# Kernel optimization log

Measured on AMD Instinct MI355X. Metric: run time of the kernel, lower is better.

## Reference

```python
"""Hybrid autoregressive decoder trunk: 4 pre-norm residual layers.

Even layers: one combined input projection feeds two parallel head groups,
  A = multi-head latent attention (low-rank compressed q and kv, decoupled rotary key),
  B = LongNet-style dilated sliding-window attention (mixture of (window, dilation)
      patterns merged by softmax denominators, ALiBi bias);
  their head outputs are concatenated into one output projection.
Odd layers: C = sliding-window grouped-query attention (window 128) with learned
  per-head attention sinks and ALiBi bias, in banded blocks.
Every layer is followed by a dense SwiGLU FFN. One final RMSNorm.

Input  x: (BATCH, SEQ, D_MODEL) float32
Output  : (BATCH, SEQ, D_MODEL)
"""
import math
import jax, jax.numpy as jnp
from jax import lax

D_MODEL = 1024
BATCH = 1
SEQ = 16384
DEPTH = 4

EPS = 1e-6
BLOCK = 128

MLA_HEADS = 8
MLA_Q_LORA = 256
MLA_KV_LORA = 128
MLA_NOPE = 64
MLA_ROPE = 32
MLA_V = 64
ROPE_BASE = 10000.0

DIL_HEADS = 8
DIL_HEAD_DIM = 64
DIL_PATTERNS = ((128, 1), (512, 4), (2048, 16))

SWA_Q_HEADS = 16
SWA_KV_HEADS = 2
SWA_HEAD_DIM = 64
SWA_WINDOW = 128

D_FF = -(-8 * D_MODEL // (3 * 256)) * 256

N_EVEN = (DEPTH + 1) // 2
N_ODD = DEPTH // 2

MIX_IN_A = MLA_Q_LORA + MLA_KV_LORA + MLA_ROPE
MIX_IN_B = 3 * DIL_HEADS * DIL_HEAD_DIM
MIX_IN = MIX_IN_A + MIX_IN_B
MIX_OUT = MLA_HEADS * MLA_V + DIL_HEADS * DIL_HEAD_DIM
MLA_QK = MLA_NOPE + MLA_ROPE
SWA_QKV = (SWA_Q_HEADS + 2 * SWA_KV_HEADS) * SWA_HEAD_DIM
SWA_OUT = SWA_Q_HEADS * SWA_HEAD_DIM


def _rmsnorm(x, g):
    xf = x.astype(jnp.float32)
    y = xf * lax.rsqrt(jnp.mean(xf * xf, axis=-1, keepdims=True) + EPS)
    return (y * g.astype(jnp.float32)).astype(x.dtype)


def _alibi_slopes(n):
    return jnp.exp2(-8.0 * jnp.arange(1, n + 1, dtype=jnp.float32) / n)


def _rope_tables(seq, dim):
    pos = jnp.arange(seq, dtype=jnp.float32)
    inv_freq = ROPE_BASE ** (-jnp.arange(0, dim, 2, dtype=jnp.float32) / dim)
    ang = pos[:, None] * inv_freq[None, :]
    return jnp.cos(ang), jnp.sin(ang)


def _rope(x, cos, sin):
    half = x.shape[-1] // 2
    x1, x2 = x[..., :half], x[..., half:]
    c = cos.astype(x.dtype)
    s = sin.astype(x.dtype)
    return jnp.concatenate([x1 * c - x2 * s, x2 * c + x1 * s], axis=-1)


def _to_blocks(t):
    b, s, h, d = t.shape
    return t.reshape(b, s // BLOCK, BLOCK, h, d).transpose(1, 0, 2, 3, 4)


def _from_blocks(t):
    nb, b, blk, h, d = t.shape
    return t.transpose(1, 0, 2, 3, 4).reshape(b, nb * blk, h * d)


def _mla_causal_attention(q, k, v):
    S = q.shape[1]
    nb = S // BLOCK
    scale = 1.0 / math.sqrt(q.shape[-1])
    kpos = jnp.arange(S)

    def one(args):
        qi, bi = args
        s = jnp.einsum('bqhd,bshd->bhqs', qi, k).astype(jnp.float32) * scale
        qpos = bi * BLOCK + jnp.arange(BLOCK)
        s = jnp.where((kpos[None, :] <= qpos[:, None])[None, None], s, -jnp.inf)
        p = jax.nn.softmax(s, axis=-1)
        return jnp.einsum('bhqs,bshd->bqhd', p.astype(v.dtype), v)

    out = lax.map(one, (_to_blocks(q), jnp.arange(nb)))
    return _from_blocks(out)


def _dilated_attention(q, k, v, slopes):
    S = q.shape[1]
    nb = S // BLOCK
    scale = 1.0 / math.sqrt(q.shape[-1])

    def one(args):
        qi, bi = args
        qpos = bi * BLOCK + jnp.arange(BLOCK)
        outs, lses = [], []
        for window, dil in DIL_PATTERNS:
            offs = dil * jnp.arange(window // dil + 1)
            kpos = qpos[:, None] - offs[None, :]
            valid = kpos >= 0
            idx = jnp.maximum(kpos, 0)
            kg = jnp.take(k, idx, axis=1)
            vg = jnp.take(v, idx, axis=1)
            s = jnp.einsum('bqhd,bqjhd->bhqj', qi, kg).astype(jnp.float32) * scale
            s = s - slopes[:, None, None] * offs.astype(jnp.float32)[None, None, :]
            s = jnp.where(valid[None, None], s, -jnp.inf)
            lse = jax.nn.logsumexp(s, axis=-1)
            p = jnp.exp(s - lse[..., None])
            outs.append(jnp.einsum('bhqj,bqjhd->bqhd', p.astype(v.dtype), vg))
            lses.append(lse)
        w = jax.nn.softmax(jnp.stack(lses, axis=0), axis=0)
        w = w.transpose(0, 1, 3, 2)[..., None].astype(v.dtype)
        return jnp.sum(w * jnp.stack(outs, axis=0), axis=0)

    out = lax.map(one, (_to_blocks(q), jnp.arange(nb)))
    return _from_blocks(out)


def _swa_sink_attention(q, k, v, sinks, slopes):
    B_, S, Hq, dh = q.shape
    Hkv = k.shape[2]
    G = Hq // Hkv
    nb = S // BLOCK
    scale = 1.0 / math.sqrt(dh)
    qb = q.reshape(B_, nb, BLOCK, Hkv, G, dh)

    def band(t):
        cur = t.reshape(B_, nb, BLOCK, Hkv, dh)
        prev = jnp.pad(t, ((0, 0), (BLOCK, 0), (0, 0), (0, 0)))[:, :S].reshape(B_, nb, BLOCK, Hkv, dh)
        return jnp.concatenate([prev, cur], axis=2)

    kb, vb = band(k), band(v)
    qi = jnp.arange(BLOCK)
    kj = jnp.arange(2 * BLOCK)
    dist = qi[:, None] + BLOCK - kj[None, :]
    kpos = jnp.arange(nb)[:, None] * BLOCK - BLOCK + kj[None, :]
    valid = ((dist >= 0) & (dist < SWA_WINDOW))[None] & (kpos >= 0)[:, None, :]
    s = jnp.einsum('bnqkgd,bnjkd->bnkgqj', qb, kb).astype(jnp.float32) * scale
    s = s - slopes.reshape(Hkv, G)[:, :, None, None] * dist.astype(jnp.float32)
    s = jnp.where(valid[None, :, None, None], s, -jnp.inf)
    sink = jnp.broadcast_to(sinks.astype(jnp.float32).reshape(1, 1, Hkv, G, 1, 1), s.shape[:-1] + (1,))
    p = jax.nn.softmax(jnp.concatenate([s, sink], axis=-1), axis=-1)[..., :-1]
    o = jnp.einsum('bnkgqj,bnjkd->bnqkgd', p.astype(v.dtype), vb)
    return o.reshape(B_, S, Hq * dh)


def _even_mixer(h, w_in, g_q, g_kv, w_uq, w_ukv, w_out, cos, sin, dil_slopes):
    B_, S, _ = h.shape
    proj = h @ w_in
    o1 = MLA_Q_LORA
    o2 = o1 + MLA_KV_LORA
    o3 = o2 + MLA_ROPE
    nd = DIL_HEADS * DIL_HEAD_DIM
    c_q, c_kv, k_r = proj[..., :o1], proj[..., o1:o2], proj[..., o2:o3]
    qB = proj[..., o3:o3 + nd].reshape(B_, S, DIL_HEADS, DIL_HEAD_DIM)
    kB = proj[..., o3 + nd:o3 + 2 * nd].reshape(B_, S, DIL_HEADS, DIL_HEAD_DIM)
    vB = proj[..., o3 + 2 * nd:o3 + 3 * nd].reshape(B_, S, DIL_HEADS, DIL_HEAD_DIM)
    qA = (_rmsnorm(c_q, g_q) @ w_uq).reshape(B_, S, MLA_HEADS, MLA_QK)
    q_nope, q_rope = qA[..., :MLA_NOPE], qA[..., MLA_NOPE:]
    q_rope = _rope(q_rope, cos[None, :, None, :], sin[None, :, None, :])
    kv = (_rmsnorm(c_kv, g_kv) @ w_ukv).reshape(B_, S, MLA_HEADS, MLA_NOPE + MLA_V)
    k_nope, vA = kv[..., :MLA_NOPE], kv[..., MLA_NOPE:]
    k_rope = _rope(k_r, cos[None], sin[None])
    k_rope = jnp.broadcast_to(k_rope[:, :, None, :], (B_, S, MLA_HEADS, MLA_ROPE))
    oA = _mla_causal_attention(jnp.concatenate([q_nope, q_rope], axis=-1),
                               jnp.concatenate([k_nope, k_rope], axis=-1), vA)
    oB = _dilated_attention(qB, kB, vB, dil_slopes)
    return jnp.concatenate([oA, oB], axis=-1) @ w_out


def _odd_mixer(h, w_qkv, sinks, w_out, swa_slopes):
    B_, S, _ = h.shape
    qkv = h @ w_qkv
    nq = SWA_Q_HEADS * SWA_HEAD_DIM
    nk = SWA_KV_HEADS * SWA_HEAD_DIM
    q = qkv[..., :nq].reshape(B_, S, SWA_Q_HEADS, SWA_HEAD_DIM)
    k = qkv[..., nq:nq + nk].reshape(B_, S, SWA_KV_HEADS, SWA_HEAD_DIM)
    v = qkv[..., nq + nk:].reshape(B_, S, SWA_KV_HEADS, SWA_HEAD_DIM)
    return _swa_sink_attention(q, k, v, sinks, swa_slopes) @ w_out


def _swiglu(h, w_gate_up, w_down):
    gu = h @ w_gate_up
    gate, up = gu[..., :D_FF], gu[..., D_FF:]
    return (jax.nn.silu(gate) * up) @ w_down


def setup_inputs(seed: int = 0) -> dict:
    key = jax.random.key(seed)
    ks = jax.random.split(key, 16)
    f32 = jnp.float32

    def w(k, shape, fan_in):
        return jax.random.normal(k, shape, f32) * (fan_in ** -0.5)

    def gain(k, shape):
        return 1.0 + 0.05 * jax.random.normal(k, shape, f32)

    return {
        "x": jax.random.normal(ks[0], (BATCH, SEQ, D_MODEL), f32),
        "attn_norm": gain(ks[1], (DEPTH, D_MODEL)),
        "ffn_norm": gain(ks[2], (DEPTH, D_MODEL)),
        "final_norm": gain(ks[3], (D_MODEL,)),
        "e_w_in": w(ks[4], (N_EVEN, D_MODEL, MIX_IN), D_MODEL),
        "e_q_norm": gain(ks[5], (N_EVEN, MLA_Q_LORA)),
        "e_kv_norm": gain(ks[6], (N_EVEN, MLA_KV_LORA)),
        "e_w_uq": w(ks[7], (N_EVEN, MLA_Q_LORA, MLA_HEADS * MLA_QK), MLA_Q_LORA),
        "e_w_ukv": w(ks[8], (N_EVEN, MLA_KV_LORA, MLA_HEADS * (MLA_NOPE + MLA_V)), MLA_KV_LORA),
        "e_w_out": w(ks[9], (N_EVEN, MIX_OUT, D_MODEL), MIX_OUT),
        "o_w_qkv": w(ks[10], (N_ODD, D_MODEL, SWA_QKV), D_MODEL),
        "o_sinks": jax.random.normal(ks[11], (N_ODD, SWA_Q_HEADS), f32),
        "o_w_out": w(ks[12], (N_ODD, SWA_OUT, D_MODEL), SWA_OUT),
        "f_w_gate_up": w(ks[13], (DEPTH, D_MODEL, 2 * D_FF), D_MODEL),
        "f_w_down": w(ks[14], (DEPTH, D_FF, D_MODEL), D_FF),
    }


def reference(x, attn_norm, ffn_norm, final_norm, e_w_in, e_q_norm, e_kv_norm, e_w_uq,
              e_w_ukv, e_w_out, o_w_qkv, o_sinks, o_w_out, f_w_gate_up, f_w_down):
    S = x.shape[1]
    cos, sin = _rope_tables(S, MLA_ROPE)
    dil_slopes = _alibi_slopes(DIL_HEADS)
    swa_slopes = _alibi_slopes(SWA_Q_HEADS)
    h = x
    for layer in range(DEPTH):
        i = layer // 2
        hn = _rmsnorm(h, attn_norm[layer])
        if layer % 2 == 0:
            mix = _even_mixer(hn, e_w_in[i], e_q_norm[i], e_kv_norm[i], e_w_uq[i],
                              e_w_ukv[i], e_w_out[i], cos, sin, dil_slopes)
        else:
            mix = _odd_mixer(hn, o_w_qkv[i], o_sinks[i], o_w_out[i], swa_slopes)
        h = h + mix
        h = h + _swiglu(_rmsnorm(h, ffn_norm[layer]), f_w_gate_up[layer], f_w_down[layer])
    return _rmsnorm(h, final_norm)
```

## Files before the change

kernel.hip:

```cpp
#include <hip/hip_runtime.h>
#include <hip/hip_cooperative_groups.h>
#include <cstdio>
#include <cstdint>
namespace cg = cooperative_groups;
namespace pg8 {
#define PG8_LAS __attribute__((address_space(3)))
typedef unsigned short bf16_t;
typedef short bf16x8 __attribute__((ext_vector_type(8)));
typedef float f32x4 __attribute__((ext_vector_type(4)));
typedef unsigned u32x4 __attribute__((ext_vector_type(4)));
constexpr int BM = 256, BK = 64, HALF = 128, HTB = HALF * BK * 2  , STAGE_BYTES = 8 * HTB, NXCD = 8, WGM = 8;

__host__ __device__ __forceinline__ int lds_byte(int r, int c) { const int st = (r >> 4) * 2 + (c >> 5), rr = r & 15, cc = c & 31, ob = rr * 64 + cc * 2; return st * 1024 + (ob ^ (((ob >> 9) & 1) << 5)); }
__host__ __device__ __forceinline__ void stage_rc(int b, int& R, int& C) { const int st = b / 1024, sb = b % 1024, swz = sb ^ (((sb >> 9) & 1) << 5); R = (st >> 1) * 16 + swz / 64; C = (st & 1) * 32 + (swz % 64) / 2; }
__host__ __device__ __forceinline__ int perm32(int rho) { const int n = rho >> 4, i = rho & 15; return 8 * (i >> 2) + 4 * n + (i & 3); }

struct Unit { int pm, pn; };
struct Gemm { const bf16_t* A; const bf16_t* Bt; int M, N, K; };

struct StaticOrder {
    int nM, nN, nwg, G, c;
    __host__ __device__ void init(int M, int N, int G_, int c_) { nM = M / BM; nN = N / BM; nwg = nM * nN; G = G_; c = c_; }
    __host__ __device__ bool next(int i, Unit& u) const {
        const long L = (long)i * G + c; if (L >= nwg) return false;
// ... 467 lines not shown
#pragma unroll
    for (int q = 0; q < 2; ++q)
      pw[2 * kb + q] = (u32x4){cvtpk_s(p[kb][8 * q], p[kb][8 * q + 1]), cvtpk_s(p[kb][8 * q + 2], p[kb][8 * q + 3]), cvtpk_s(p[kb][8 * q + 4], p[kb][8 * q + 5]), cvtpk_s(p[kb][8 * q + 6], p[kb][8 * q + 7])};
#pragma unroll
  for (int kc = 0; kc < 4; ++kc) {
    const bf16x8 vf0 = (bf16x8){vl0[kc][0], vl0[kc][1], vl0[kc][2], vl0[kc][3], vh0[kc][0], vh0[kc][1], vh0[kc][2], vh0[kc][3]};
    const bf16x8 vf1 = (bf16x8){vl1[kc][0], vl1[kc][1], vl1[kc][2], vl1[kc][3], vh1[kc][0], vh1[kc][1], vh1[kc][2], vh1[kc][3]};
    const bf16x8 pb = __builtin_bit_cast(bf16x8, pw[kc]);
    st.o0 = __builtin_amdgcn_mfma_f32_32x32x16_bf16(vf0, pb, st.o0, 0, 0, 0);
    st.o1 = __builtin_amdgcn_mfma_f32_32x32x16_bf16(vf1, pb, st.o1, 0, 0, 0);
    vl0[kc] = vtr(vb + (kc + 4) * 1024); vh0[kc] = vtr(vb + (kc + 4) * 1024 + 512); vl1[kc] = vtr(vb + vdh + (kc + 4) * 1024); vh1[kc] = vtr(vb + vdh + (kc + 4) * 1024 + 512);
  }
#pragma unroll
  for (int kc = 0; kc < 4; ++kc) {
    const bf16x8 vf0 = (bf16x8){vl0[kc][0], vl0[kc][1], vl0[kc][2], vl0[kc][3], vh0[kc][0], vh0[kc][1], vh0[kc][2], vh0[kc][3]};
    const bf16x8 vf1 = (bf16x8){vl1[kc][0], vl1[kc][1], vl1[kc][2], vl1[kc][3], vh1[kc][0], vh1[kc][1], vh1[kc][2], vh1[kc][3]};
    const bf16x8 pb = __builtin_bit_cast(bf16x8, pw[kc + 4]);
    st.o0 = __builtin_amdgcn_mfma_f32_32x32x16_bf16(vf0, pb, st.o0, 0, 0, 0);
    st.o1 = __builtin_amdgcn_mfma_f32_32x32x16_bf16(vf1, pb, st.o1, 0, 0, 0);
  }
}

__device__ __forceinline__ void attn_store(const SoftState& st, float l, bf16_t* Orow, int hi) {
  const float inv = 1.f / l;
#pragma unroll
  for (int g = 0; g < 4; ++g) {
    u32x2 w0, w1;
    w0.x = cvtpk_s(st.o0[4 * g] * inv, st.o0[4 * g + 1] * inv); w0.y = cvtpk_s(st.o0[4 * g + 2] * inv, st.o0[4 * g + 3] * inv);
    w1.x = cvtpk_s(st.o1[4 * g] * inv, st.o1[4 * g + 1] * inv); w1.y = cvtpk_s(st.o1[4 * g + 2] * inv, st.o1[4 * g + 3] * inv);
    *(u32x2*)(Orow + 8 * g + 4 * hi) = w0; *(u32x2*)(Orow + 32 + 8 * g + 4 * hi) = w1;
  }
}

constexpr int WK_RS = 144, WK_BYTES = 384 * WK_RS, WV_OFF = WK_BYTES, WV_DH = 384 * 64;
__device__ __forceinline__ void win_loadg(u32x4 (&kr)[6], u32x4 (&vr)[6], const bf16_t* Kg, int kpitch, const bf16_t* Vg, int vpitch, int r, int d, int b, int tid) {
#pragma unroll
  for (int i = 0; i < 6; ++i) { const int idx = tid + 512 * i, row = idx >> 3, ch = idx & 7; int j = 256 * b - 128 + row; j = j < 0 ? 0 : j; const size_t pos = (size_t)(r + d * j);
    kr[i] = *(const u32x4*)(Kg + pos * kpitch + ch * 8); vr[i] = *(const u32x4*)(Vg + pos * vpitch + ch * 8); }
}
__device__ __forceinline__ void win_stores(LAS unsigned char* lds, const u32x4 (&kr)[6], const u32x4 (&vr)[6], int tid) {
#pragma unroll
  for (int i = 0; i < 6; ++i) { const int idx = tid + 512 * i, row = idx >> 3, ch = idx & 7;
    *(LAS u32x4*)(lds + row * WK_RS + ch * 16) = kr[i]; *(LAS u32x4*)(lds + WV_OFF + (ch >> 2) * WV_DH + row * 64 + (ch & 3) * 16) = vr[i]; }
}
__device__ __forceinline__ void win_loadq(bf16x8 (&qf)[4], const bf16_t* Qg, int qpitch, int r, int d, int b, int wid, int lane) {
  const size_t pos = (size_t)(r + d * (256 * b + 32 * wid + (lane & 31)));
#pragma unroll
  for (int c = 0; c < 4; ++c) qf[c] = *(const bf16x8*)(Qg + pos * qpitch + 16 * c + 8 * (lane >> 5));
}
template <int MODE, bool SINK>
__device__ __forceinline__ void win_compute(LAS const unsigned char* lds, const bf16x8 (&qf)[4], bf16_t* Og, int opitch, float* lse, int lsepitch, int r, int d, int b, float slope2d, float sink2, int wid, int lane) {
  const int r32 = lane & 31, hi = lane >> 5;
  const size_t pos = (size_t)(r + d * (256 * b + 32 * wid + r32));
  SoftState st; soft_init(st);
  const int t0 = wid >> 1;
#pragma unroll 1
  for (int tt = 0; tt < 3; ++tt) { const int t = t0 + tt;
    if (256 * b - 128 + 64 * t + 63 < 0) continue;
    const int a0 = 32 * wid + r32 + 128 - 64 * t - 4 * hi, a1 = 256 * b - 128 + 64 * t + 4 * hi;
    attn_subtile<64, MODE>(st, qf, (LAS const char*)lds + 64 * t * WK_RS, WK_RS, (LAS const char*)lds + WV_OFF + 64 * t * 64, WV_DH, lane, tt != 1, a0, a1, slope2d);
  }
  float l = st.l + __shfl_xor(st.l, 32);
  if (SINK) l += ex2(sink2 - st.m);
  attn_store(st, l, Og + pos * opitch, hi);
  if (lse != nullptr && hi == 0) lse[pos * lsepitch] = st.m + __builtin_amdgcn_logf(l);
}

constexpr int MK_RS = 208, MK_BYTES = 128 * MK_RS, MV_DH = 128 * 64, MBUF = MK_BYTES + 2 * MV_DH;
template <int PM = 0>
__device__ __forceinline__ void mla_unit(LAS unsigned char* lds, const bf16_t* qA, const bf16_t* kA, const bf16_t* vA, bf16_t* ocat, int h, int qb, int tid, int wid, int lane) {
  const int r32 = lane & 31, hi = lane >> 5;
  const int q0 = 256 * qb, NT = 2 * qb + 2;
  const bf16_t* Kg = kA + h * 96; const bf16_t* Vg = vA + h * 64;
  const size_t pos = (size_t)(q0 + 32 * wid + r32);
  bf16x8 qf[6];
#pragma unroll
  for (int c = 0; c < 6; ++c) qf[c] = *(const bf16x8*)(qA + pos * 768 + h * 96 + 16 * c + 8 * hi);
  int kgo[4], vgo[2];
#pragma unroll
  for (int i = 0; i < 4; ++i) { const int c13 = 64 * (wid + 8 * i) + lane, row = c13 / 13; int ch = c13 - row * 13; ch = ch > 11 ? 11 : ch; kgo[i] = (row * 768 + ch * 8) * 2; }
#pragma unroll
  for (int i = 0; i < 2; ++i) { const int cv = 64 * (wid + 8 * i) + lane, dh = cv >> 9, row = (cv & 511) >> 2, c4 = cv & 3; vgo[i] = (row * 512 + (dh * 4 + c4) * 8) * 2; }
#define MLA_DMA(t, bufi) do { const char* kt_ = (const char*)(Kg + (size_t)(128 * (t)) * 768); const char* vt_ = (const char*)(Vg + (size_t)(128 * (t)) * 512); \
    _Pragma("unroll") for (int i = 0; i < 3; ++i) __builtin_amdgcn_global_load_lds((const unsigned*)(kt_ + kgo[i]), (LAS unsigned*)(lds + (bufi) * MBUF + (wid + 8 * i) * 1024), 16, 0, 0); \
    if (wid < 2) __builtin_amdgcn_global_load_lds((const unsigned*)(kt_ + kgo[3]), (LAS unsigned*)(lds + (bufi) * MBUF + (wid + 24) * 1024), 16, 0, 0); \
    _Pragma("unroll") for (int i = 0; i < 2; ++i) __builtin_amdgcn_global_load_lds((const unsigned*)(vt_ + vgo[i]), (LAS unsigned*)(lds + (bufi) * MBUF + MK_BYTES + (wid + 8 * i) * 1024), 16, 0, 0); } while (0)
  SoftState st; soft_init(st);
  MLA_DMA(0, 0);
  __syncthreads();
  const int qlo = q0 + 32 * wid;
#pragma unroll 1
  for (int t = 0; t < NT; ++t) {
    const int buf = t & 1;
    if (t + 1 < NT) MLA_DMA(t + 1, buf ^ 1);
    if (t < 2 * qb) {
      attn_tile128(st, qf, (LAS const char*)lds + buf * MBUF, MK_RS, (LAS const char*)lds + buf * MBUF + MK_BYTES, MV_DH, lane);
    } else {
#pragma unroll 1
      for (int sub = 0; sub < 2; ++sub) {
        const int kbase = 128 * t + 64 * sub;
        if (kbase > qlo + 31) continue;
        const bool need_mask = (kbase + 63 > qlo);
        const int a0 = (qlo + r32) - (kbase + 4 * hi);
        attn_subtile<96, 1, PM>(st, qf, (LAS const char*)lds + buf * MBUF + 64 * sub * MK_RS, MK_RS, (LAS const char*)lds + buf * MBUF + MK_BYTES + 64 * sub * 64, MV_DH, lane, need_mask, a0, 0, 0.f);
      }
    }
    __syncthreads();
  }
#undef MLA_DMA
  const float l = st.l + __shfl_xor(st.l, 32);
  attn_store(st, l, ocat + pos * 1024 + h * 64, hi);
}

__device__ __forceinline__ unsigned f2bf(float f) { unsigned u = __builtin_bit_cast(unsigned, f); return (u + 0x7fffu + ((u >> 16) & 1u)) >> 16; }
__device__ __forceinline__ unsigned pk2(float lo, float hi) { return f2bf(lo) | (f2bf(hi) << 16); }
__device__ __forceinline__ float wave_sum(float v) {
#pragma unroll
  for (int o = 1; o < 64; o <<= 1) v += __shfl_xor(v, o);
  return v;
}
template <class F>
__device__ __forceinline__ void tr_item(const float* W, int K, int Nsrc, const float* gk, bf16_t* WT, int Ndst, LAS float* scr, int item, int lane, F srccol) {
  (void)scr;
  const int nblk = Ndst / 64, kb = item / nblk, nb = item - kb * nblk, k0 = 64 * kb, n = 64 * nb + lane;
  const int sc = srccol(n);
  const float* src = W + (size_t)k0 * Nsrc + (sc >= 0 ? sc : 0);
  bf16_t* dst = WT + (size_t)n * K + k0;
#pragma unroll 1
  for (int c0 = 0; c0 < 8; c0 += 4) {
    float v[4][8];
#pragma unroll
    for (int cc = 0; cc < 4; ++cc)
#pragma unroll
      for (int e = 0; e < 8; ++e) v[cc][e] = __builtin_nontemporal_load(src + (size_t)(8 * (c0 + cc) + e) * Nsrc);
#pragma unroll
    for (int cc = 0; cc < 4; ++cc) {
      if (gk) {
#pragma unroll
        for (int e = 0; e < 8; ++e) v[cc][e] *= gk[k0 + 8 * (c0 + cc) + e];
      }
      if (sc < 0) {
#pragma unroll
        for (int e = 0; e < 8; ++e) v[cc][e] = 0.f;
      }
      u32x4 o; o.x = pk2(v[cc][0], v[cc][1]); o.y = pk2(v[cc][2], v[cc][3]); o.z = pk2(v[cc][4], v[cc][5]); o.w = pk2(v[cc][6], v[cc][7]);
      *(u32x4*)(dst + 8 * (c0 + cc)) = o;
    }
  }
}
struct ColId { __device__ int operator()(int n) const { return n; } };
struct ColWin { __device__ int operator()(int n) const { if (n < 384) return n; if (n < 416) { const int j = n - 384; return 384 + (j >> 1) + 16 * (j & 1); } if (n < 512) return -1; return n - 96; } };
struct ColUq { __device__ int operator()(int n) const { const int h = n / 96, j = n - h * 96; if (j < 64) return n; const int t = j - 64; return h * 96 + 64 + (t >> 1) + 16 * (t & 1); } };
struct ColGu { __device__ int operator()(int n) const { const int pn = n >> 8, t = n & 255; return t < 128 ? 128 * pn + t : DFF + 128 * pn + (t - 128); } };

__device__ __forceinline__ void convert_ffn(KPtr pk, int l, int w, int nw, int lane) {
  unsigned char* ws = pk->ws;
  constexpr int I_GU = 16 * 88, I_WD = 44 * 16, N_F = I_GU + I_WD;
  for (int r = w; r < N_F; r += nw) {
    if (r < I_GU) tr_item(pk->f_w_gate_up + (size_t)l * DM * 2 * DFF, DM, 2 * DFF, pk->ffn_norm + l * DM, (bf16_t*)(ws + WS_WGU) + (size_t)l * 2 * DFF * DM, 2 * DFF, (LAS float*)nullptr, r, lane, ColGu());
    else tr_item(pk->f_w_down + (size_t)l * DFF * DM, DFF, DM, nullptr, (bf16_t*)(ws + WS_WD) + (size_t)l * DM * DFF, DM, (LAS float*)nullptr, r - I_GU, lane, ColId());
  }
}

__device__ __forceinline__ void convert_mix1(KPtr pk, int w, int nw, int lane) {
  unsigned char* ws = pk->ws; constexpr int i = 1;
  constexpr int I_WIN = 16 * 32, I_UQ = 4 * 12, I_UKV = 2 * 16, I_EO = 16 * 16, I_OQ = 16 * 20, I_OO = 16 * 16, N_E = I_WIN + I_UQ + I_UKV + I_EO, N_O = I_OQ + I_OO;
  LAS float* scr = nullptr;
  for (int it = w; it < N_E + N_O; it += nw) { int r = it;
    if (r < I_WIN) { tr_item(pk->e_w_in + (size_t)i * DM * 1952, DM, 1952, pk->attn_norm + (2 * i) * DM, (bf16_t*)(ws + WS_WIN) + (size_t)i * 2048 * DM, 2048, scr, r, lane, ColWin()); continue; } r -= I_WIN;
    if (r < I_UQ) { tr_item(pk->e_w_uq + (size_t)i * 256 * 768, 256, 768, pk->e_q_norm + i * 256, (bf16_t*)(ws + WS_WUQ) + (size_t)i * 768 * 256, 768, scr, r, lane, ColUq()); continue; } r -= I_UQ;
    if (r < I_UKV) { tr_item(pk->e_w_ukv + (size_t)i * 128 * 1024, 128, 1024, pk->e_kv_norm + i * 128, (bf16_t*)(ws + WS_WUKV) + (size_t)i * 1024 * 128, 1024, scr, r, lane, ColId()); continue; } r -= I_UKV;
    if (r < I_EO) { tr_item(pk->e_w_out + (size_t)i * DM * DM, DM, DM, nullptr, (bf16_t*)(ws + WS_EWOUT) + (size_t)i * DM * DM, DM, scr, r, lane, ColId()); continue; } r -= I_EO;
    if (r < I_OQ) tr_item(pk->o_w_qkv + (size_t)i * DM * 1280, DM, 1280, pk->attn_norm + (2 * i + 1) * DM, (bf16_t*)(ws + WS_OQKV) + (size_t)i * 1280 * DM, 1280, scr, r, lane, ColId());
    else tr_item(pk->o_w_out + (size_t)i * DM * DM, DM, DM, nullptr, (bf16_t*)(ws + WS_OWOUT) + (size_t)i * DM * DM, DM, scr, r - I_OQ, lane, ColId());
  }
}

__device__ __forceinline__ void prologue(KPtr pk, LAS unsigned char* lds, int tid, int wid, int lane) {
  unsigned char* ws = pk->ws;
  const int G = gridDim.x, gw = blockIdx.x * 8 + wid, NGW = G * 8, gt = blockIdx.x * 512 + tid, NGT = G * 512;
  LAS float* scr = (LAS float*)(lds + wid * 8448);
  constexpr int I_WIN = 16 * 32, I_UQ = 4 * 12, I_UKV = 2 * 16, I_EO = 16 * 16, I_OQ = 16 * 20, I_OO = 16 * 16, I_GU = 16 * 88, I_WD = 44 * 16;
  constexpr int N_E = I_WIN + I_UQ + I_UKV + I_EO, N_O = I_OQ + I_OO, N_F = I_GU + I_WD;
  constexpr int NITEMS = N_E + N_O + N_F;
  for (int it = gw; it < NITEMS; it += NGW) {
    int r = it;
    if (r < N_F) { const int l = 0;
      if (r < I_GU) tr_item(pk->f_w_gate_up + (size_t)l * DM * 2 * DFF, DM, 2 * DFF, pk->ffn_norm + l * DM, (bf16_t*)(ws + WS_WGU) + (size_t)l * 2 * DFF * DM, 2 * DFF, scr, r, lane, ColGu());
      else tr_item(pk->f_w_down + (size_t)l * DFF * DM, DFF, DM, nullptr, (bf16_t*)(ws + WS_WD) + (size_t)l * DM * DFF, DM, scr, r - I_GU, lane, ColId());
      continue; }
    r -= N_F;
    if (r < N_E) { const int i = 0;
      if (r < I_WIN) { tr_item(pk->e_w_in + (size_t)i * DM * 1952, DM, 1952, pk->attn_norm + (2 * i) * DM, (bf16_t*)(ws + WS_WIN) + (size_t)i * 2048 * DM, 2048, scr, r, lane, ColWin()); continue; } r -= I_WIN;
      if (r < I_UQ) { tr_item(pk->e_w_uq + (size_t)i * 256 * 768, 256, 768, pk->e_q_norm + i * 256, (bf16_t*)(ws + WS_WUQ) + (size_t)i * 768 * 256, 768, scr, r, lane, ColUq()); continue; } r -= I_UQ;
      if (r < I_UKV) { tr_item(pk->e_w_ukv + (size_t)i * 128 * 1024, 128, 1024, pk->e_kv_norm + i * 128, (bf16_t*)(ws + WS_WUKV) + (size_t)i * 1024 * 128, 1024, scr, r, lane, ColId()); continue; } r -= I_UKV;
      tr_item(pk->e_w_out + (size_t)i * DM * DM, DM, DM, nullptr, (bf16_t*)(ws + WS_EWOUT) + (size_t)i * DM * DM, DM, scr, r, lane, ColId());
      continue; }
    r -= N_E;
    { const int i = 0;
      if (r < I_OQ) tr_item(pk->o_w_qkv + (size_t)i * DM * 1280, DM, 1280, pk->attn_norm + (2 * i + 1) * DM, (bf16_t*)(ws + WS_OQKV) + (size_t)i * 1280 * DM, 1280, scr, r, lane, ColId());
      else tr_item(pk->o_w_out + (size_t)i * DM * DM, DM, DM, nullptr, (bf16_t*)(ws + WS_OWOUT) + (size_t)i * DM * DM, DM, scr, r - I_OQ, lane, ColId()); }
  }
  float* ss0 = ssp_k(ws, 0);
  bf16_t* hb = (bf16_t*)(ws + WS_HB);
  for (int m = gw; m < S_; m += 2 * NGW) {
    const int m2 = m + NGW;
    const bool has2 = m2 < S_;
    const f32x4* xr = (const f32x4*)(pk->x + (size_t)m * DM) + lane; const f32x4* xr2 = (const f32x4*)(pk->x + (size_t)(has2 ? m2 : m) * DM) + lane;
    f32x4 v[4], w[4]; float s = 0.f, s2 = 0.f;
#pragma unroll
    for (int j = 0; j < 4; ++j) { v[j] = __builtin_nontemporal_load(xr + 64 * j); w[j] = __builtin_nontemporal_load(xr2 + 64 * j); }
#pragma unroll
    for (int j = 0; j < 4; ++j) { s += sq4(v[j]); s2 += sq4(w[j]); }
    s = wave_sum(s); s2 = wave_sum(s2);
    u32x2* o8 = (u32x2*)(hb + (size_t)m * DM) + lane;
#pragma unroll
    for (int j = 0; j < 4; ++j) { u32x2 q; q.x = pk2(v[j][0], v[j][1]); q.y = pk2(v[j][2], v[j][3]); o8[64 * j] = q; }
    if (lane < 16) ss0[(size_t)m * 16 + lane] = lane == 0 ? s : 0.f;
    if (has2) {
      u32x2* o82 = (u32x2*)(hb + (size_t)m2 * DM) + lane;
#pragma unroll
      for (int j = 0; j < 4; ++j) { u32x2 q; q.x = pk2(w[j][0], w[j][1]); q.y = pk2(w[j][2], w[j][3]); o82[64 * j] = q; }
      if (lane < 16) ss0[(size_t)m2 * 16 + lane] = lane == 0 ? s2 : 0.f;
    }
  }
  f32x2_t* cs = (f32x2_t*)(ws + WS_CS);
  for (int i = gt; i < S_ * 16; i += NGT) { const int pos = i >> 4, k = i & 15;
    const float inv_freq = exp2f(-(float)k * (13.287712379549449f / 16.f));
    const float ang = (float)pos * inv_freq;
    const float n = rintf(ang * 0.15915494309189535f);
    float rr = fmaf(-n, 6.28125f, ang); rr = fmaf(-n, 0.0019353071795864769f, rr);
    cs[i] = (f32x2_t){__cosf(rr), __sinf(rr)}; }
}

__device__ __forceinline__ void dil_merge(const bf16_t* dpart, const float* lse, bf16_t* ocat, int gt, int NGT) {
  for (int idx = gt; idx < S_ * 64; idx += NGT) { const int pos = idx >> 6, c = idx & 63, h = c >> 3;
    const float l0 = lse[(size_t)pos * 8 + h], l1 = lse[((size_t)S_ + pos) * 8 + h], l2 = lse[((size_t)2 * S_ + pos) * 8 + h];
    const float mx = fmaxf(l0, fmaxf(l1, l2)); float w0 = ex2(l0 - mx), w1 = ex2(l1 - mx), w2 = ex2(l2 - mx); const float inv = 1.f / (w0 + w1 + w2); w0 *= inv; w1 *= inv; w2 *= inv;
    const u32x4 a = *(const u32x4*)(dpart + (size_t)pos * 512 + c * 8), b = *(const u32x4*)(dpart + ((size_t)S_ + pos) * 512 + c * 8), d = *(const u32x4*)(dpart + ((size_t)2 * S_ + pos) * 512 + c * 8);
    u32x4 o;
#pragma unroll
    for (int e = 0; e < 4; ++e) {
      const float alo = __uint_as_float(a[e] << 16), ahi = __uint_as_float(a[e] & 0xffff0000u), blo = __uint_as_float(b[e] << 16), bhi = __uint_as_float(b[e] & 0xffff0000u), dlo = __uint_as_float(d[e] << 16), dhi = __uint_as_float(d[e] & 0xffff0000u);
      o[e] = pk2(w0 * alo + w1 * blo + w2 * dlo, w0 * ahi + w1 * bhi + w2 * dhi); }
    *(u32x4*)(ocat + (size_t)pos * 1024 + 512 + c * 8) = o; }
}


#ifdef NO_GEMM
#define GEMMCALL(...) do{}while(0)
#else
#define GEMMCALL(...) __VA_ARGS__
// ... 120 lines not shown

#ifndef REP_MLA
#define REP_MLA 1
#endif
#ifndef REP_GU
#define REP_GU 1
#endif
#ifndef REP_WIN
#define REP_WIN 1
#endif
#ifndef REP_PRO
#define REP_PRO 1
#endif
#ifndef REP_SYNC
#define REP_SYNC 1
#endif
#define GSYNC() do { _Pragma("unroll 1") for (int rs_ = 0; rs_ < REP_SYNC; ++rs_) { KPtr pb_ = (KPtr)__builtin_amdgcn_kernarg_segment_ptr(); asm volatile("" : "+s"(pb_)); XcdBarrier xb_; xb_.bar = (unsigned*)(pb_->ws + WS_BAR); xb_.x = xb_xcc_id(); xb_.st = (volatile LAS unsigned*)(lds + XB_LDS_OFF); xcd_barrier(xb_); } } while (0)
__global__ void __launch_bounds__(512, 2) mega_fwd(Params p) {
  extern __shared__ __attribute__((aligned(16))) unsigned char lds_raw[];
  LAS unsigned char* lds = (LAS unsigned char*)lds_raw;
  cg::grid_group grid = cg::this_grid();
  int wid0 = __builtin_amdgcn_readfirstlane(threadIdx.x >> 6); asm volatile("" : "+s"(wid0));
  if (threadIdx.x < 2) ((volatile LAS unsigned*)(lds + XB_LDS_OFF))[threadIdx.x] = 0u;
  __syncthreads();
  { KPtr pb_ = (KPtr)__builtin_amdgcn_kernarg_segment_ptr(); (void)xcd_barrier_post((unsigned*)(pb_->ws + WS_BAR), (volatile LAS unsigned*)(lds + XB_LDS_OFF)); }
#define FRESH() KPtr pp = (KPtr)__builtin_amdgcn_kernarg_segment_ptr(); asm volatile("" : "+s"(pp)); unsigned char* ws = pp->ws; \
  int w0_ = wid0; asm volatile("" : "+s"(w0_)); int ln0_; asm volatile("v_mbcnt_lo_u32_b32 %0, -1, 0\n\tv_mbcnt_hi_u32_b32 %0, -1, %0" : "=v"(ln0_)); int tid_ = w0_ * 64 + ln0_; const int lane_ = tid_ & 63; const int wid_ = __builtin_amdgcn_readfirstlane(tid_ >> 6); (void)lane_; (void)wid_; \
  int bx = blockIdx.x; asm volatile("" : "+s"(bx)); int G = gridDim.x; asm volatile("" : "+s"(G)); \

#define WSB(off) ((bf16_t*)(ws + (off)))

  _Pragma("unroll 1") for (int rep = 0; rep < REP_PRO; ++rep) { FRESH(); PROCALL(prologue(pp, lds, tid_, wid_, lane_)); }
  { KPtr pz_ = (KPtr)__builtin_amdgcn_kernarg_segment_ptr(); asm volatile("" : "+s"(pz_)); if (pz_->ws == nullptr) grid.sync(); }
  GSYNC();

#pragma unroll 1
  for (int layer = 0; layer < 4; ++layer) {
    const int i = layer >> 1;
    const int G0 = gridDim.x, bx0 = blockIdx.x; (void)G0; (void)bx0;
    if ((layer & 1) == 0) {
      { FRESH();
        pg8::Gemm g{WSB(WS_HB), WSB(WS_WIN) + (size_t)i * 2048 * DM, S_, 2048, DM}; pg8::StaticOrder SO; SO.init(S_, 2048, G, bx);
        EpiEvenIn E{ws, layer};
        GEMMCALL0(pg8::gemm_phase<EpiEvenIn, pg8::StaticOrder, true, true>(lds, g, SO, E, tid_)); }
      GSYNC();
      { FRESH();
        pg8::Gemm g{WSB(WS_CQ), WSB(WS_WUQ) + (size_t)i * 768 * 256, S_, 768, 256}; pg8::StaticOrder SO; SO.init(S_, 768, G, bx);
        EpiUq E{ws, i};
        GEMMCALL1(pg8::gemm_phase<EpiUq, pg8::StaticOrder, true, true>(lds, g, SO, E, tid_)); }
      { FRESH();
        pg8::Gemm g{WSB(WS_CKV), WSB(WS_WUKV) + (size_t)i * 1024 * 128, S_, 1024, 128}; pg8::StaticOrder SO; SO.init(S_, 1024, G, bx);
        EpiUkv E{ws, i};
        GEMMCALL2(pg8::gemm_phase<EpiUkv, pg8::StaticOrder, true, true>(lds, g, SO, E, tid_)); }
      {
#define DIL_DECODE(un) const int pat = ((un) % 1536) >> 9, rem = (un) & 511, h = rem >> 6, blk = rem & 63; \
        const int d = pat == 0 ? 1 : (pat == 1 ? 4 : 16); const int bpr = 64 / d; const int r = blk / bpr, b = blk - r * bpr;
        u32x4 kr[6], vr[6]; bf16x8 qn[4];
        { FRESH(); DIL_DECODE(bx0); win_loadg(kr, vr, WSB(WS_KB) + h * 64, 512, WSB(WS_VB) + h * 64, 512, r, d, b, tid_); win_loadq(qn, WSB(WS_QB) + h * 64, 512, r, d, b, wid_, lane_); }
#pragma unroll 1
        for (int un = bx0; un < 1536 * REP_WIN; un += G0) {
          FRESH();
          win_stores(lds, kr, vr, tid_);
          bf16x8 qf[4];
#pragma unroll
          for (int q_ = 0; q_ < 4; ++q_) qf[q_] = qn[q_];
          __syncthreads();
          if (un + G0 < 1536 * REP_WIN) { DIL_DECODE(un + G0); win_loadg(kr, vr, WSB(WS_KB) + h * 64, 512, WSB(WS_VB) + h * 64, 512, r, d, b, tid_); win_loadq(qn, WSB(WS_QB) + h * 64, 512, r, d, b, wid_, lane_); }
          DIL_DECODE(un);
          const float slope2d = exp2f(-(float)(h + 1)) * LOG2E * (float)d;
          WINCALL(win_compute<2, false>(lds, qf, WSB(WS_DPART) + (size_t)pat * S_ * 512 + h * 64, 512, (float*)(ws + WS_LSE) + (size_t)pat * S_ * 8 + h, 8, r, d, b, slope2d, 0.f, wid_, lane_));
          __syncthreads();
        }
#undef DIL_DECODE
      }
      GSYNC();
#pragma unroll 1
      for (int v = bx0; v < 512 * REP_MLA; v += G0) {
        FRESH(); const int vv = v & 511, h = vv & 7, s = (vv >> 3) & 31, qb = vv < 256 ? 63 - s : s;
        MLACALL(mla_unit(lds, WSB(WS_QA), WSB(WS_KA), WSB(WS_VA), WSB(WS_OCAT), h, qb, tid_, wid_, lane_));
      }
      { FRESH(); dil_merge(WSB(WS_DPART), (const float*)(ws + WS_LSE), WSB(WS_OCAT), bx * 512 + tid_, G * 512); }
      GSYNC();
    } else {
      { FRESH();
        pg8::Gemm g{WSB(WS_HB), WSB(WS_OQKV) + (size_t)i * 1280 * DM, S_, 1280, DM}; pg8::StaticOrder SO; SO.init(S_, 1280, G, bx);
        EpiOddQkv E{ws, 2 * layer};
        GEMMCALL3(pg8::gemm_phase<EpiOddQkv, pg8::StaticOrder, true, true>(lds, g, SO, E, tid_)); }
      if (layer == 1) { FRESH();
        const int nwg = (S_ / 256) * (1280 / 256), busy = nwg % G;
        if (busy == 0) convert_mix1(pp, bx * 8 + wid_, G * 8, lane_);
        else if (bx >= busy) convert_mix1(pp, (bx - busy) * 8 + wid_, (G - busy) * 8, lane_); }
      GSYNC();
#pragma unroll 1
      for (int un = bx0; un < 256 * REP_WIN; un += G0) {
        FRESH();
        const int kvh = (un & 255) >> 7, rem = un & 127, b = rem >> 1, qg = rem & 1;
        { u32x4 kr[6], vr[6]; win_loadg(kr, vr, WSB(WS_OK) + kvh * 64, 128, WSB(WS_OV) + kvh * 64, 128, 0, 1, b, tid_); win_stores(lds, kr, vr, tid_); }
        __syncthreads();
        bf16x8 qn[4]; win_loadq(qn, WSB(WS_OQ) + (kvh * 8 + qg * 4) * 64, 1024, 0, 1, b, wid_, lane_);
#pragma unroll 1
        for (int e = 0; e < 4; ++e) { const int qh = kvh * 8 + qg * 4 + e;
          bf16x8 qf[4];
#pragma unroll
          for (int q_ = 0; q_ < 4; ++q_) qf[q_] = qn[q_];
          if (e < 3) win_loadq(qn, WSB(WS_OQ) + (qh + 1) * 64, 1024, 0, 1, b, wid_, lane_);
          const float slope2d = exp2f(-0.5f * (float)(qh + 1)) * LOG2E;
          const float sink2 = pp->o_sinks[i * 16 + qh] * LOG2E;
          WINCALL(win_compute<3, true>(lds, qf, WSB(WS_OCAT) + qh * 64, 1024, nullptr, 0, 0, 1, b, slope2d, sink2, wid_, lane_)); }
        __syncthreads();
      }
      GSYNC();
    }
    { FRESH();
      const bf16_t* wt = (layer & 1) == 0 ? WSB(WS_EWOUT) + (size_t)i * DM * DM : WSB(WS_OWOUT) + (size_t)i * DM * DM;
      pg8::Gemm g{WSB(WS_OCAT), wt, S_, DM, DM}; pg8::StaticOrder SO; SO.init(S_, DM, G, bx);
      EpiResid E{ws, 2 * layer + 1};
      GEMMCALL4(pg8::gemm_phase<EpiResid, pg8::StaticOrder, true, true>(lds, g, SO, E, tid_)); }
    GSYNC();
    { FRESH();
      pg8::Gemm g{WSB(WS_HB), WSB(WS_WGU) + (size_t)layer * 2 * DFF * DM, S_, 2 * DFF, DM}; pg8::StaticOrder SO; SO.init(S_, 2 * DFF, G, bx);
      EpiSwiGLU E{ws, 2 * layer + 1};
      GEMMCALL5(pg8::gemm_phase<EpiSwiGLU, pg8::StaticOrder, true, true>(lds, g, SO, E, tid_)); }
    if (layer < 3) { FRESH();
      const int nwg = (S_ / 256) * (2 * DFF / 256), busy = nwg % G;
      if (busy == 0) convert_ffn(pp, layer + 1, bx * 8 + wid_, G * 8, lane_);
      else if (bx >= busy) convert_ffn(pp, layer + 1, (bx - busy) * 8 + wid_, (G - busy) * 8, lane_); }
#ifdef DUP_GU
    GSYNC();
    { FRESH();
      pg8::Gemm g{WSB(WS_HB), WSB(WS_WGU) + (size_t)layer * 2 * DFF * DM, S_, 2 * DFF, DM}; pg8::StaticOrder SO; SO.init(S_, 2 * DFF, G, bx);
      EpiSwiGLU E{ws, 2 * layer + 1};
      pg8::gemm_phase<EpiSwiGLU, pg8::StaticOrder, true, true>(lds, g, SO, E, tid_); }
#endif
    GSYNC();
    { FRESH();
      pg8::Gemm g{WSB(WS_MID), WSB(WS_WD) + (size_t)layer * DM * DFF, S_, DM, DFF}; pg8::StaticOrder SO; SO.init(S_, DM, G, bx);
      EpiResid E{ws, 2 * layer + 2};
      GEMMCALL6(pg8::gemm_phase<EpiResid, pg8::StaticOrder, true, true>(lds, g, SO, E, tid_)); }
    GSYNC();
  }
  { FRESH(); const float* ss8 = ssp_k(ws, 8); const int gw = bx * 8 + wid_, NGW = G * 8;
    f32x4 gv[4];
#pragma unroll
    for (int j = 0; j < 4; ++j) gv[j] = ((const f32x4*)pp->final_norm)[lane_ + 64 * j];
// ... 32 lines not shown
```

Before: 2.778 ms.

## Single-pass window attention, prologue converts all layer weights, drop dilated prefetch

The window attention compute is rewritten from a three-subtile online-softmax loop into one pass. It computes all five 32-key score blocks with MFMA, applies the ALiBi bias and masks, and does a single max/exp/sum before the PV MFMAs with double-buffered transposed V loads. Separately, conversion of the layer-1 weights moves from the idle blocks of the odd-layer QKV GEMM into the prologue. The register prefetch of the next dilated unit's K/V/Q is removed in favour of a simpler load-store-sync loop. These are independent changes with mixed effects: the softmax and the simpler loop cut per-tile overhead, while the extra prologue work and the lost load overlap may add time.

```diff
diff --git a/kernel.hip b/kernel.hip
--- a/kernel.hip
+++ b/kernel.hip
@@ -543,18 +543,71 @@
 __device__ __forceinline__ void win_compute(LAS const unsigned char* lds, const bf16x8 (&qf)[4], bf16_t* Og, int opitch, float* lse, int lsepitch, int r, int d, int b, float slope2d, float sink2, int wid, int lane) {
   const int r32 = lane & 31, hi = lane >> 5;
   const size_t pos = (size_t)(r + d * (256 * b + 32 * wid + r32));
-  SoftState st; soft_init(st);
-  const int t0 = wid >> 1;
-#pragma unroll 1
-  for (int tt = 0; tt < 3; ++tt) { const int t = t0 + tt;
-    if (256 * b - 128 + 64 * t + 63 < 0) continue;
-    const int a0 = 32 * wid + r32 + 128 - 64 * t - 4 * hi, a1 = 256 * b - 128 + 64 * t + 4 * hi;
-    attn_subtile<64, MODE>(st, qf, (LAS const char*)lds + 64 * t * WK_RS, WK_RS, (LAS const char*)lds + WV_OFF + 64 * t * 64, WV_DH, lane, tt != 1, a0, a1, slope2d);
-  }
-  float l = st.l + __shfl_xor(st.l, 32);
-  if (SINK) l += ex2(sink2 - st.m);
+  LAS const char* ka = (LAS const char*)lds + (32 * wid + r32) * WK_RS + hi * 16;
+  f32x16 p[5];
+#pragma unroll
+  for (int j = 0; j < 5; ++j) {
+    bf16x8 kf[4];
+#pragma unroll
+    for (int c = 0; c < 4; ++c) kf[c] = *(const LAS bf16x8*)(ka + (32 * j) * WK_RS + c * 32);
+    p[j] = f32x16{};
+#pragma unroll
+    for (int c = 0; c < 4; ++c) p[j] = __builtin_amdgcn_mfma_f32_32x32x16_bf16(kf[c], qf[c], p[j], 0, 0, 0);
+    if (j & 1) __builtin_amdgcn_sched_barrier(0);
+  }
+  LAS const char* vb = (LAS const char*)lds + WV_OFF + (32 * wid) * 64 + ((lane >> 4) & 1) * 32 + (lane & 3) * 8 + (4 * hi + ((lane & 15) >> 2)) * 64;
+  s16x4 vl0[2], vh0[2], vl1[2], vh1[2];
+#pragma unroll
+  for (int kc = 0; kc < 2; ++kc) { vl0[kc] = vtr(vb + kc * 1024); vh0[kc] = vtr(vb + kc * 1024 + 512); vl1[kc] = vtr(vb + WV_DH + kc * 1024); vh1[kc] = vtr(vb + WV_DH + kc * 1024 + 512); }
+  const int e = r32 - 4 * hi; const float fe = (float)e, nf0 = -slope2d;
+#pragma unroll
+  for (int j = 0; j < 5; ++j)
+#pragma unroll
+    for (int rr = 0; rr < 16; ++rr) p[j][rr] = __builtin_fmaf(nf0, (float)(128 - 32 * j - ROFF(rr)) + fe, p[j][rr]);
+  constexpr int lim0 = (MODE == 2) ? 0 : -1;
+#pragma unroll
+  for (int rr = 0; rr < 16; ++rr) { if (e - ROFF(rr) > lim0) p[0][rr] = -INFINITY; if (e - ROFF(rr) < 0) p[4][rr] = -INFINITY; }
+  const int kabs0 = 256 * b + 32 * wid - 128;
+  if (kabs0 < 0) {
+    const int ka0 = kabs0 + 4 * hi;
+#pragma unroll
+    for (int j = 0; j < 5; ++j)
+#pragma unroll
+      for (int rr = 0; rr < 16; ++rr) { if (ka0 + 32 * j + ROFF(rr) < 0) p[j][rr] = -INFINITY; }
+  }
+  float m0 = fmaxf(p[0][0], p[1][0]), m1 = fmaxf(p[2][0], p[3][0]), m2 = fmaxf(p[4][0], p[0][1]), m3 = fmaxf(p[1][1], p[2][1]);
+  m0 = fmaxf(m0, p[3][1]); m1 = fmaxf(m1, p[4][1]);
+#pragma unroll
+  for (int rr = 2; rr < 16; ++rr) { m0 = fmaxf(m0, fmaxf(p[0][rr], p[1][rr])); m1 = fmaxf(m1, fmaxf(p[2][rr], p[3][rr])); m2 = fmaxf(m2, p[4][rr]); }
+  float mx = fmaxf(fmaxf(m0, m1), fmaxf(m2, m3));
+  { auto sw = __builtin_amdgcn_permlane32_swap(__float_as_uint(mx), __float_as_uint(mx), false, false); mx = fmaxf(__uint_as_float(sw[0]), __uint_as_float(sw[1])); }
+  float s0 = 0.f, s1 = 0.f, s2 = 0.f, s3 = 0.f, s4 = 0.f;
+#pragma unroll
+  for (int rr = 0; rr < 16; ++rr) {
+    p[0][rr] = ex2(p[0][rr] - mx); p[1][rr] = ex2(p[1][rr] - mx); p[2][rr] = ex2(p[2][rr] - mx); p[3][rr] = ex2(p[3][rr] - mx); p[4][rr] = ex2(p[4][rr] - mx);
+    s0 += p[0][rr]; s1 += p[1][rr]; s2 += p[2][rr]; s3 += p[3][rr]; s4 += p[4][rr]; }
+  float l = ((s0 + s1) + (s2 + s3)) + s4;
+  u32x4 pw[10];
+#pragma unroll
+  for (int j = 0; j < 5; ++j)
+#pragma unroll
+    for (int q = 0; q < 2; ++q)
+      pw[2 * j + q] = (u32x4){cvtpk_s(p[j][8 * q], p[j][8 * q + 1]), cvtpk_s(p[j][8 * q + 2], p[j][8 * q + 3]), cvtpk_s(p[j][8 * q + 4], p[j][8 * q + 5]), cvtpk_s(p[j][8 * q + 6], p[j][8 * q + 7])};
+  SoftState st; st.o0 = f32x16{}; st.o1 = f32x16{};
+#pragma unroll
+  for (int kc = 0; kc < 10; ++kc) {
+    const int s = kc & 1;
+    const bf16x8 vf0 = (bf16x8){vl0[s][0], vl0[s][1], vl0[s][2], vl0[s][3], vh0[s][0], vh0[s][1], vh0[s][2], vh0[s][3]};
+    const bf16x8 vf1 = (bf16x8){vl1[s][0], vl1[s][1], vl1[s][2], vl1[s][3], vh1[s][0], vh1[s][1], vh1[s][2], vh1[s][3]};
+    const bf16x8 pb = __builtin_bit_cast(bf16x8, pw[kc]);
+    st.o0 = __builtin_amdgcn_mfma_f32_32x32x16_bf16(vf0, pb, st.o0, 0, 0, 0);
+    st.o1 = __builtin_amdgcn_mfma_f32_32x32x16_bf16(vf1, pb, st.o1, 0, 0, 0);
+    if (kc + 2 < 10) { vl0[s] = vtr(vb + (kc + 2) * 1024); vh0[s] = vtr(vb + (kc + 2) * 1024 + 512); vl1[s] = vtr(vb + WV_DH + (kc + 2) * 1024); vh1[s] = vtr(vb + WV_DH + (kc + 2) * 1024 + 512); }
+  }
+  l += __shfl_xor(l, 32);
+  if (SINK) l += ex2(sink2 - mx);
   attn_store(st, l, Og + pos * opitch, hi);
-  if (lse != nullptr && hi == 0) lse[pos * lsepitch] = st.m + __builtin_amdgcn_logf(l);
+  if (lse != nullptr && hi == 0) lse[pos * lsepitch] = mx + __builtin_amdgcn_logf(l);
 }
 
 constexpr int MK_RS = 208, MK_BYTES = 128 * MK_RS, MV_DH = 128 * 64, MBUF = MK_BYTES + 2 * MV_DH;
@@ -653,27 +706,13 @@
   }
 }
 
-__device__ __forceinline__ void convert_mix1(KPtr pk, int w, int nw, int lane) {
-  unsigned char* ws = pk->ws; constexpr int i = 1;
-  constexpr int I_WIN = 16 * 32, I_UQ = 4 * 12, I_UKV = 2 * 16, I_EO = 16 * 16, I_OQ = 16 * 20, I_OO = 16 * 16, N_E = I_WIN + I_UQ + I_UKV + I_EO, N_O = I_OQ + I_OO;
-  LAS float* scr = nullptr;
-  for (int it = w; it < N_E + N_O; it += nw) { int r = it;
-    if (r < I_WIN) { tr_item(pk->e_w_in + (size_t)i * DM * 1952, DM, 1952, pk->attn_norm + (2 * i) * DM, (bf16_t*)(ws + WS_WIN) + (size_t)i * 2048 * DM, 2048, scr, r, lane, ColWin()); continue; } r -= I_WIN;
-    if (r < I_UQ) { tr_item(pk->e_w_uq + (size_t)i * 256 * 768, 256, 768, pk->e_q_norm + i * 256, (bf16_t*)(ws + WS_WUQ) + (size_t)i * 768 * 256, 768, scr, r, lane, ColUq()); continue; } r -= I_UQ;
-    if (r < I_UKV) { tr_item(pk->e_w_ukv + (size_t)i * 128 * 1024, 128, 1024, pk->e_kv_norm + i * 128, (bf16_t*)(ws + WS_WUKV) + (size_t)i * 1024 * 128, 1024, scr, r, lane, ColId()); continue; } r -= I_UKV;
-    if (r < I_EO) { tr_item(pk->e_w_out + (size_t)i * DM * DM, DM, DM, nullptr, (bf16_t*)(ws + WS_EWOUT) + (size_t)i * DM * DM, DM, scr, r, lane, ColId()); continue; } r -= I_EO;
-    if (r < I_OQ) tr_item(pk->o_w_qkv + (size_t)i * DM * 1280, DM, 1280, pk->attn_norm + (2 * i + 1) * DM, (bf16_t*)(ws + WS_OQKV) + (size_t)i * 1280 * DM, 1280, scr, r, lane, ColId());
-    else tr_item(pk->o_w_out + (size_t)i * DM * DM, DM, DM, nullptr, (bf16_t*)(ws + WS_OWOUT) + (size_t)i * DM * DM, DM, scr, r - I_OQ, lane, ColId());
-  }
-}
-
 __device__ __forceinline__ void prologue(KPtr pk, LAS unsigned char* lds, int tid, int wid, int lane) {
   unsigned char* ws = pk->ws;
   const int G = gridDim.x, gw = blockIdx.x * 8 + wid, NGW = G * 8, gt = blockIdx.x * 512 + tid, NGT = G * 512;
   LAS float* scr = (LAS float*)(lds + wid * 8448);
   constexpr int I_WIN = 16 * 32, I_UQ = 4 * 12, I_UKV = 2 * 16, I_EO = 16 * 16, I_OQ = 16 * 20, I_OO = 16 * 16, I_GU = 16 * 88, I_WD = 44 * 16;
   constexpr int N_E = I_WIN + I_UQ + I_UKV + I_EO, N_O = I_OQ + I_OO, N_F = I_GU + I_WD;
-  constexpr int NITEMS = N_E + N_O + N_F;
+  constexpr int NITEMS = 2 * N_E + 2 * N_O + N_F;
   for (int it = gw; it < NITEMS; it += NGW) {
     int r = it;
     if (r < N_F) { const int l = 0;
@@ -681,14 +720,14 @@
       else tr_item(pk->f_w_down + (size_t)l * DFF * DM, DFF, DM, nullptr, (bf16_t*)(ws + WS_WD) + (size_t)l * DM * DFF, DM, scr, r - I_GU, lane, ColId());
       continue; }
     r -= N_F;
-    if (r < N_E) { const int i = 0;
+    if (r < 2 * N_E) { const int i = r / N_E; r -= i * N_E;
       if (r < I_WIN) { tr_item(pk->e_w_in + (size_t)i * DM * 1952, DM, 1952, pk->attn_norm + (2 * i) * DM, (bf16_t*)(ws + WS_WIN) + (size_t)i * 2048 * DM, 2048, scr, r, lane, ColWin()); continue; } r -= I_WIN;
       if (r < I_UQ) { tr_item(pk->e_w_uq + (size_t)i * 256 * 768, 256, 768, pk->e_q_norm + i * 256, (bf16_t*)(ws + WS_WUQ) + (size_t)i * 768 * 256, 768, scr, r, lane, ColUq()); continue; } r -= I_UQ;
       if (r < I_UKV) { tr_item(pk->e_w_ukv + (size_t)i * 128 * 1024, 128, 1024, pk->e_kv_norm + i * 128, (bf16_t*)(ws + WS_WUKV) + (size_t)i * 1024 * 128, 1024, scr, r, lane, ColId()); continue; } r -= I_UKV;
       tr_item(pk->e_w_out + (size_t)i * DM * DM, DM, DM, nullptr, (bf16_t*)(ws + WS_EWOUT) + (size_t)i * DM * DM, DM, scr, r, lane, ColId());
       continue; }
-    r -= N_E;
-    { const int i = 0;
+    r -= 2 * N_E;
+    { const int i = r / N_O; r -= i * N_O;
       if (r < I_OQ) tr_item(pk->o_w_qkv + (size_t)i * DM * 1280, DM, 1280, pk->attn_norm + (2 * i + 1) * DM, (bf16_t*)(ws + WS_OQKV) + (size_t)i * 1280 * DM, 1280, scr, r, lane, ColId());
       else tr_item(pk->o_w_out + (size_t)i * DM * DM, DM, DM, nullptr, (bf16_t*)(ws + WS_OWOUT) + (size_t)i * DM * DM, DM, scr, r - I_OQ, lane, ColId()); }
   }
@@ -915,26 +954,17 @@
         pg8::Gemm g{WSB(WS_CKV), WSB(WS_WUKV) + (size_t)i * 1024 * 128, S_, 1024, 128}; pg8::StaticOrder SO; SO.init(S_, 1024, G, bx);
         EpiUkv E{ws, i};
         GEMMCALL2(pg8::gemm_phase<EpiUkv, pg8::StaticOrder, true, true>(lds, g, SO, E, tid_)); }
-      {
-#define DIL_DECODE(un) const int pat = ((un) % 1536) >> 9, rem = (un) & 511, h = rem >> 6, blk = rem & 63; \
+#pragma unroll 1
+      for (int un = bx0; un < 1536 * REP_WIN; un += G0) {
+        FRESH();
+        const int pat = (un % 1536) >> 9, rem = un & 511, h = rem >> 6, blk = rem & 63;
         const int d = pat == 0 ? 1 : (pat == 1 ? 4 : 16); const int bpr = 64 / d; const int r = blk / bpr, b = blk - r * bpr;
-        u32x4 kr[6], vr[6]; bf16x8 qn[4];
-        { FRESH(); DIL_DECODE(bx0); win_loadg(kr, vr, WSB(WS_KB) + h * 64, 512, WSB(WS_VB) + h * 64, 512, r, d, b, tid_); win_loadq(qn, WSB(WS_QB) + h * 64, 512, r, d, b, wid_, lane_); }
-#pragma unroll 1
-        for (int un = bx0; un < 1536 * REP_WIN; un += G0) {
-          FRESH();
-          win_stores(lds, kr, vr, tid_);
-          bf16x8 qf[4];
-#pragma unroll
-          for (int q_ = 0; q_ < 4; ++q_) qf[q_] = qn[q_];
-          __syncthreads();
-          if (un + G0 < 1536 * REP_WIN) { DIL_DECODE(un + G0); win_loadg(kr, vr, WSB(WS_KB) + h * 64, 512, WSB(WS_VB) + h * 64, 512, r, d, b, tid_); win_loadq(qn, WSB(WS_QB) + h * 64, 512, r, d, b, wid_, lane_); }
-          DIL_DECODE(un);
-          const float slope2d = exp2f(-(float)(h + 1)) * LOG2E * (float)d;
-          WINCALL(win_compute<2, false>(lds, qf, WSB(WS_DPART) + (size_t)pat * S_ * 512 + h * 64, 512, (float*)(ws + WS_LSE) + (size_t)pat * S_ * 8 + h, 8, r, d, b, slope2d, 0.f, wid_, lane_));
-          __syncthreads();
-        }
-#undef DIL_DECODE
+        { u32x4 kr[6], vr[6]; win_loadg(kr, vr, WSB(WS_KB) + h * 64, 512, WSB(WS_VB) + h * 64, 512, r, d, b, tid_); win_stores(lds, kr, vr, tid_); }
+        bf16x8 qf[4]; win_loadq(qf, WSB(WS_QB) + h * 64, 512, r, d, b, wid_, lane_);
+        __syncthreads();
+        const float slope2d = exp2f(-(float)(h + 1)) * LOG2E * (float)d;
+        WINCALL(win_compute<2, false>(lds, qf, WSB(WS_DPART) + (size_t)pat * S_ * 512 + h * 64, 512, (float*)(ws + WS_LSE) + (size_t)pat * S_ * 8 + h, 8, r, d, b, slope2d, 0.f, wid_, lane_));
+        __syncthreads();
       }
       GSYNC();
 #pragma unroll 1
@@ -949,10 +979,6 @@
         pg8::Gemm g{WSB(WS_HB), WSB(WS_OQKV) + (size_t)i * 1280 * DM, S_, 1280, DM}; pg8::StaticOrder SO; SO.init(S_, 1280, G, bx);
         EpiOddQkv E{ws, 2 * layer};
         GEMMCALL3(pg8::gemm_phase<EpiOddQkv, pg8::StaticOrder, true, true>(lds, g, SO, E, tid_)); }
-      if (layer == 1) { FRESH();
-        const int nwg = (S_ / 256) * (1280 / 256), busy = nwg % G;
-        if (busy == 0) convert_mix1(pp, bx * 8 + wid_, G * 8, lane_);
-        else if (bx >= busy) convert_mix1(pp, (bx - busy) * 8 + wid_, (G - busy) * 8, lane_); }
       GSYNC();
 #pragma unroll 1
       for (int un = bx0; un < 256 * REP_WIN; un += G0) {
```

Measured after the change: 2.749 ms. About the same (-1.1%).
